# Kernel optimization log

Hardware: AMD Instinct MI355X
Metric: run time of the kernel (lower is better)

The kernel has to match this reference:

```python
import jax, jax.numpy as jnp
from jax import lax

D_MODEL = 1024
BATCH = 8
SEQ = 4096
DEPTH = 4

GRID_W = 64
CTX_LEN = 256
HEAD_DIM = 64
MIX_WIDTH = D_MODEL
CONV_WIDTH_A = D_MODEL // 4
RWKV_WIDTH = 3 * D_MODEL // 8
LRU_WIDTH = MIX_WIDTH - CONV_WIDTH_A - RWKV_WIDTH
RWKV_HEADS = RWKV_WIDTH // HEAD_DIM
LRU_BLOCKS = LRU_WIDTH // HEAD_DIM
W_LORA = 64
A_LORA = 64
G_LORA = 128
RWKV_COLS = 3 * RWKV_WIDTH + W_LORA + A_LORA + G_LORA
IN_COLS = 3 * CONV_WIDTH_A + RWKV_COLS + 2 * LRU_WIDTH
D_FF = 2816
LRU_C = 8.0
LRU_CONV = 4
NORM_EPS = 1e-6
GN_EPS = 64e-5


def rmsnorm(x, g):
    xf = x.astype(jnp.float32)
    y = xf * lax.rsqrt(jnp.mean(xf * xf, axis=-1, keepdims=True) + NORM_EPS)
    return (y * g.astype(jnp.float32)).astype(x.dtype)


def adaln(cvec, w, b):
    return jnp.split(jax.nn.silu(cvec) @ w + b, 9, axis=-1)


def modulate(h, shift, scale):
    return h * (1.0 + scale) + shift


def macaron_ffn(s, m, g, w_gu, w_down):
    h = modulate(rmsnorm(s, g), m[0], m[1])
    gate, up = jnp.split(h @ w_gu, 2, axis=-1)
    return s + 0.5 * m[2] * ((jax.nn.silu(gate) * up) @ w_down)


def shift_seq(u, o):
    if o == 0:
        return u
    t_len = u.shape[-2]
    pad = [(0, 0)] * u.ndim
    if o > 0:
        pad[-2] = (0, o)
        return jnp.pad(u, pad)[..., o:o + t_len, :]
    pad[-2] = (-o, 0)
    return jnp.pad(u, pad)[..., :t_len, :]


def dwconv(u, w, offsets):
    out = w[0] * shift_seq(u, offsets[0])
    for j in range(1, len(offsets)):
        out = out + w[j] * shift_seq(u, offsets[j])
    return out


def to_col_major(t, rows):
    b, s, ch = t.shape
    return t.reshape(b, rows, GRID_W, ch).transpose(0, 2, 1, 3).reshape(b, s, ch)


def from_col_major(t, rows):
    b, s, ch = t.shape
    return t.reshape(b, GRID_W, rows, ch).transpose(0, 2, 1, 3).reshape(b, s, ch)


def short_conv_mixer(p, conv_w, line_len):
    bg, cg, xin = jnp.split(p, 3, axis=-1)
    u = cg * xin
    b, t_len, ch = u.shape
    u = u.reshape(b, t_len // line_len, line_len, ch)
    y = dwconv(u, conv_w, (-1, 0, 1)).reshape(b, t_len, ch)
    return bg * y


def rwkv_scan(s0, r, w, k, v, kk, a, reverse):
    def step(s, inp):
        r_t, w_t, k_t, v_t, kk_t, a_t = inp
        sa = jnp.einsum('bhvk,bhk->bhv', s, -kk_t)
        s = (s * w_t[:, :, None, :] + sa[..., None] * (kk_t * a_t)[:, :, None, :]
             + v_t[..., None] * k_t[:, :, None, :])
        return s, jnp.einsum('bhvk,bhk->bhv', s, r_t)
    xs = tuple(jnp.moveaxis(t, 1, 0) for t in (r, w, k, v, kk, a))
    s_fin, y = lax.scan(step, s0, xs, reverse=reverse)
    return s_fin, jnp.moveaxis(y, 0, 1)


def rwkv_mixer(p, mu, w0, w2, a0, a2, g2, k_k, k_a, r_k, lnx_g, lnx_b, init):
    dt = p.dtype
    bsz, t_len, _ = p.shape
    R = RWKV_WIDTH
    p = p + mu[0] * (shift_seq(p, -1) - p) + mu[1] * (shift_seq(p, 1) - p)
    r, k, v, dw, da, dg = jnp.split(p, [R, 2 * R, 3 * R, 3 * R + W_LORA, 3 * R + W_LORA + A_LORA], axis=-1)

    def heads(t):
        return t.astype(jnp.float32).reshape(bsz, t_len, RWKV_HEADS, HEAD_DIM)

    g = jax.nn.sigmoid(dg) @ g2
    kk = heads(k * k_k)
    kk = kk * lax.rsqrt(jnp.sum(kk * kk, axis=-1, keepdims=True) + 1e-12)
    rh, vh = heads(r), heads(v)
    rk = r_k.astype(jnp.float32).reshape(RWKV_HEADS, HEAD_DIM)
    tw = jnp.tanh(dw)
    ys, bonuses, finals = [], [], []
    for d in range(2):
        w_log = -jax.nn.softplus(-(w0[d] + tw @ w2[d]).astype(jnp.float32)) - 0.5
        decay = jnp.exp(-jnp.exp(w_log))
        a = jax.nn.sigmoid(a0[d] + da @ a2[d])
        kd = heads(k * (1.0 + (a - 1.0) * k_a))
        s_fin, y = rwkv_scan(init[d], rh, heads(decay), kd, vh, kk, heads(a), reverse=(d == 1))
        ys.append(y)
        bonuses.append(jnp.sum(rh * kd * rk, axis=-1, keepdims=True) * vh)
        finals.append(s_fin)
    y_sum = ys[0] + ys[1]
    mean = jnp.mean(y_sum, axis=-1, keepdims=True)
    var = jnp.mean(jnp.square(y_sum - mean), axis=-1, keepdims=True)
    gn = ((y_sum - mean) * lax.rsqrt(var + GN_EPS)).reshape(bsz, t_len, R) * lnx_g + lnx_b
    out = (gn + (bonuses[0] + bonuses[1]).reshape(bsz, t_len, R)) * g
    return out.astype(dt), (finals[0], finals[1])


def block_diag(u, w):
    b, t_len, _ = u.shape
    ub = u.reshape(b, t_len, LRU_BLOCKS, HEAD_DIM)
    return jnp.einsum('btni,nij->btnj', ub, w).reshape(b, t_len, LRU_WIDTH)


def _lru_combine(e1, e2):
    a1, b1 = e1
    a2, b2 = e2
    return a1 * a2, a2 * b1 + b2


def rglru_mixer(p, conv_w, conv_b, w_r, b_r, w_i, b_i, lam, init):
    dt = p.dtype
    xr, gr = jnp.split(p, 2, axis=-1)
    hs, finals = [], []
    for d, offs in enumerate(((-3, -2, -1, 0), (0, 1, 2, 3))):
        u = dwconv(xr, conv_w[d], offs) + conv_b[d]
        rg = jax.nn.sigmoid(block_diag(u, w_r[d]) + b_r[d])
        ig = jax.nn.sigmoid(block_diag(u, w_i[d]) + b_i[d])
        log_a = -LRU_C * (jax.nn.softplus(-lam[d]) * rg).astype(jnp.float32)
        a = jnp.exp(log_a)
        bterm = jnp.sqrt(-jnp.expm1(2.0 * log_a)) * (ig * u).astype(jnp.float32)
        a_cum, h = lax.associative_scan(_lru_combine, (a, bterm), reverse=(d == 1), axis=1)
        h = h + a_cum * init[d][:, None, :]
        hs.append(h)
        finals.append(h[:, -1] if d == 0 else h[:, 0])
    out = jax.nn.gelu(gr) * (hs[0] + hs[1]).astype(dt)
    return out, (finals[0], finals[1])


def token_mixers(p, line_len, conv_a, rwkv_params, lru_params, rwkv_init, lru_init):
    pa, pb, pc = jnp.split(p, [3 * CONV_WIDTH_A, 3 * CONV_WIDTH_A + RWKV_COLS], axis=-1)
    ya = short_conv_mixer(pa, conv_a, line_len)
    yb, rwkv_fin = rwkv_mixer(pb, *rwkv_params, rwkv_init)
    yc, lru_fin = rglru_mixer(pc, *lru_params, lru_init)
    return jnp.concatenate([ya, yb, yc], axis=-1), rwkv_fin, lru_fin


def setup_inputs(seed: int = 0) -> dict:
    key = jax.random.key(seed)
    ks = iter(jax.random.split(key, 48))
    L, D, R, LW = DEPTH, D_MODEL, RWKV_WIDTH, LRU_WIDTH

    def nrm(shape, scale):
        return jax.random.normal(next(ks), shape, jnp.float32) * scale

    def uni(shape, lo, hi):
        return jax.random.uniform(next(ks), shape, jnp.float32, lo, hi)

    lam_a = uni((L, 2, LW), 0.9, 0.999)
    return {
        'x': nrm((BATCH, SEQ, D), 1.0),
        'c': nrm((BATCH, D), 1.0),
        'ctx': nrm((BATCH, CTX_LEN, D), 1.0),
        'c_ctx': nrm((D,), 1.0),
        'w_mod': nrm((L, D, 9 * D), 0.5 * D ** -0.5),
        'b_mod': nrm((L, 9 * D), 0.01),
        'g_ffn1': 1.0 + nrm((L, D), 0.05),
        'w_gu1': nrm((L, D, 2 * D_FF), D ** -0.5),
        'w_down1': nrm((L, D_FF, D), D_FF ** -0.5),
        'g_mix': 1.0 + nrm((L, D), 0.05),
        'w_in': nrm((L, D, IN_COLS), D ** -0.5),
        'conv_a': nrm((L, 3, CONV_WIDTH_A), 3 ** -0.5),
        'rwkv_mu': uni((L, 2, RWKV_COLS), 0.0, 0.5),
        'rwkv_w0': uni((L, 2, R), -4.0, 1.0),
        'rwkv_w2': nrm((L, 2, W_LORA, R), 0.5 * W_LORA ** -0.5),
        'rwkv_a0': nrm((L, 2, R), 0.5),
        'rwkv_a2': nrm((L, 2, A_LORA, R), 0.5 * A_LORA ** -0.5),
        'rwkv_g2': nrm((L, G_LORA, R), G_LORA ** -0.5),
        'rwkv_kk': 0.85 + nrm((L, R), 0.05),
        'rwkv_ka': 1.0 + nrm((L, R), 0.05),
        'rwkv_rk': nrm((L, R), 0.1),
        'rwkv_lnx_g': 1.0 + nrm((L, R), 0.05),
        'rwkv_lnx_b': nrm((L, R), 0.01),
        'lru_conv_w': nrm((L, 2, LRU_CONV, LW), LRU_CONV ** -0.5),
        'lru_conv_b': nrm((L, 2, LW), 0.01),
        'lru_w_r': nrm((L, 2, LRU_BLOCKS, HEAD_DIM, HEAD_DIM), HEAD_DIM ** -0.5),
        'lru_b_r': nrm((L, 2, LW), 0.01),
        'lru_w_i': nrm((L, 2, LRU_BLOCKS, HEAD_DIM, HEAD_DIM), HEAD_DIM ** -0.5),
        'lru_b_i': nrm((L, 2, LW), 0.01),
        'lru_lam': jnp.log(lam_a) - jnp.log1p(-lam_a),
        'w_out': nrm((L, MIX_WIDTH, D), MIX_WIDTH ** -0.5),
        'g_ffn2': 1.0 + nrm((L, D), 0.05),
        'w_gu2': nrm((L, D, 2 * D_FF), D ** -0.5),
        'w_down2': nrm((L, D_FF, D), D_FF ** -0.5),
        'g_final': 1.0 + nrm((D,), 0.05),
    }


def reference(x, c, ctx, c_ctx, w_mod, b_mod, g_ffn1, w_gu1, w_down1, g_mix, w_in, conv_a,
              rwkv_mu, rwkv_w0, rwkv_w2, rwkv_a0, rwkv_a2, rwkv_g2, rwkv_kk, rwkv_ka, rwkv_rk,
              rwkv_lnx_g, rwkv_lnx_b, lru_conv_w, lru_conv_b, lru_w_r, lru_b_r, lru_w_i, lru_b_i,
              lru_lam, w_out, g_ffn2, w_gu2, w_down2, g_final):
    bsz = x.shape[0]
    rows = x.shape[1] // GRID_W
    s_ctx = ctx
    for l in range(DEPTH):
        last = l == DEPTH - 1
        m_lat = [t[:, None, :] for t in adaln(c, w_mod[l], b_mod[l])]
        m_ctx = adaln(c_ctx, w_mod[l], b_mod[l])
        x = macaron_ffn(x, m_lat[0:3], g_ffn1[l], w_gu1[l], w_down1[l])
        s_ctx = macaron_ffn(s_ctx, m_ctx[0:3], g_ffn1[l], w_gu1[l], w_down1[l])
        p_ctx = modulate(rmsnorm(s_ctx, g_mix[l]), m_ctx[3], m_ctx[4]) @ w_in[l]
        p_lat = modulate(rmsnorm(x, g_mix[l]), m_lat[3], m_lat[4]) @ w_in[l]
        col_major = l % 2 == 1
        if col_major:
            p_lat = to_col_major(p_lat, rows)
        line_len = rows if col_major else GRID_W
        rwkv_p = (rwkv_mu[l], rwkv_w0[l], rwkv_w2[l], rwkv_a0[l], rwkv_a2[l], rwkv_g2[l],
                  rwkv_kk[l], rwkv_ka[l], rwkv_rk[l], rwkv_lnx_g[l], rwkv_lnx_b[l])
        lru_p = (lru_conv_w[l], lru_conv_b[l], lru_w_r[l], lru_b_r[l], lru_w_i[l], lru_b_i[l], lru_lam[l])
        rwkv_zero = jnp.zeros((bsz, RWKV_HEADS, HEAD_DIM, HEAD_DIM), jnp.float32)
        lru_zero = jnp.zeros((bsz, LRU_WIDTH), jnp.float32)
        y_ctx, rwkv_fin, lru_fin = token_mixers(p_ctx, s_ctx.shape[1], conv_a[l], rwkv_p, lru_p,
                                                (rwkv_zero, rwkv_zero), (lru_zero, lru_zero))
        y_lat, _, _ = token_mixers(p_lat, line_len, conv_a[l], rwkv_p, lru_p, rwkv_fin, lru_fin)
        if col_major:
            y_lat = from_col_major(y_lat, rows)
        x = x + m_lat[5] * (y_lat @ w_out[l])
        x = macaron_ffn(x, m_lat[6:9], g_ffn2[l], w_gu2[l], w_down2[l])
        if not last:
            s_ctx = s_ctx + m_ctx[5] * (y_ctx @ w_out[l])
            s_ctx = macaron_ffn(s_ctx, m_ctx[6:9], g_ffn2[l], w_gu2[l], w_down2[l])
    return rmsnorm(x, g_final)
```

## Files before the change

### kernel.hip

```cpp
#include <hip/hip_runtime.h>
#include <hip/hip_cooperative_groups.h>
#include <cstdio>
#include <cstdint>
namespace cg = cooperative_groups;
namespace pg8 {
#define PG8_LAS __attribute__((address_space(3)))
typedef unsigned short bf16_t;
typedef short bf16x8 __attribute__((ext_vector_type(8)));
typedef float f32x4 __attribute__((ext_vector_type(4)));
typedef unsigned u32x4 __attribute__((ext_vector_type(4)));
constexpr int BM = 256, BK = 64, HALF = 128, HTB = HALF * BK * 2  , STAGE_BYTES = 8 * HTB, NXCD = 8, WGM = 8;

__host__ __device__ __forceinline__ int lds_byte(int r, int c) { const int st = (r >> 4) * 2 + (c >> 5), rr = r & 15, cc = c & 31, ob = rr * 64 + cc * 2; return st * 1024 + (ob ^ (((ob >> 9) & 1) << 5)); }
__host__ __device__ __forceinline__ void stage_rc(int b, int& R, int& C) { const int st = b / 1024, sb = b % 1024, swz = sb ^ (((sb >> 9) & 1) << 5); R = (st >> 1) * 16 + swz / 64; C = (st & 1) * 32 + (swz % 64) / 2; }
__host__ __device__ __forceinline__ int perm32(int rho) { const int n = rho >> 4, i = rho & 15; return 8 * (i >> 2) + 4 * n + (i & 3); }

struct Unit { int pm, pn; };
struct Gemm { const bf16_t* A; const bf16_t* Bt; int M, N, K; };

struct StaticOrder {
    int nM, nN, nwg, G, c;
    __host__ __device__ void init(int M, int N, int G_, int c_) { nM = M / BM; nN = N / BM; nwg = nM * nN; G = G_; c = c_; }
    __host__ __device__ bool next(int i, Unit& u) const {
        const long L = (long)i * G + c; if (L >= nwg) return false;
// ... 117 lines not shown
#undef PG8_STAGE
#undef PG8_LDA
#undef PG8_LDB
#undef PG8_MMA
#undef PG8_WAIT_V
#undef PG8_WAIT_L
#undef PG8_BAR
#undef PG8_SCHED
}
}
#define LAS __attribute__((address_space(3)))
typedef unsigned short bf16;
typedef unsigned v4u __attribute__((ext_vector_type(4)));
typedef unsigned v2u __attribute__((ext_vector_type(2)));
typedef float f32x4 __attribute__((ext_vector_type(4)));
typedef float f32x2 __attribute__((ext_vector_type(2)));

constexpr int D = 1024, NB = 8, SEQ = 4096, CTX = 256, DEPTH = 4, DFF = 2816;
constexpr int MLAT = NB * SEQ, MCTX = NB * CTX, MTOT = MLAT + MCTX;
constexpr int INC = 2944, INCP = 3072;
constexpr int RW = 384, LW = 384, RC = 1408;
constexpr int QLEN = CTX + SEQ;
constexpr int PC_BG = 0, PC_CG = 256, PC_XIN = 512, PC_RW = 768, PC_XR = 2176, PC_GR = 2560;
constexpr int PC_Y = 768;
constexpr int PC_G = 1536;
constexpr int LORA_N = 2048, LORA_K = 256;
constexpr int NWAVES = 8, NTHR = 512;
constexpr int LDS_BYTES = 147456;

constexpr size_t MiB = 1u << 20;
constexpr size_t WS_BAR = 1536 * 1024, WS_BAR_BYTES = 16384;
constexpr size_t WS_MODS = 0, WS_XRCTX = 2 * MiB, WS_WT = 10 * MiB, WS_H = 52 * MiB, WS_A = 120 * MiB, WS_B = 324 * MiB;
constexpr size_t SC_ELEMS = (size_t)NB * QLEN * RW;
constexpr size_t WS_END = WS_B + 9 * SC_ELEMS * 2 + (size_t)NB * QLEN * 128 * 2;
static_assert(WS_END <= 600 * MiB, "workspace map");
static_assert(WS_A + (size_t)MTOT * INCP * 2 <= WS_B, "P fits");
constexpr size_t WT_GU1 = 0, WT_DOWN1 = WT_GU1 + (size_t)2 * DFF * D, WT_IN = WT_DOWN1 + (size_t)D * DFF, WT_OUT = WT_IN + (size_t)INCP * D,
                 WT_GU2 = WT_OUT + (size_t)D * D, WT_DOWN2 = WT_GU2 + (size_t)2 * DFF * D, WT_TOTAL = WT_DOWN2 + (size_t)D * DFF;
constexpr size_t WT_LORA = WT_TOTAL;
static_assert(WS_WT + (WT_TOTAL + (size_t)LORA_N * LORA_K) * 2 <= WS_H, "weights fit");
constexpr size_t HB_AP = 0, HB_KT = (size_t)MTOT * LORA_K * 2;
static_assert(HB_KT + (size_t)MTOT * RW * 2 <= WS_A - WS_H, "H region overlay");

enum { I_X = 0, I_C, I_CTX, I_CCTX, I_WMOD, I_BMOD, I_GFFN1, I_WGU1, I_WDOWN1, I_GMIX, I_WIN, I_CONVA, I_MU, I_W0, I_W2, I_A0, I_A2, I_G2, I_KK, I_KA, I_RK,
       I_LNG, I_LNB, I_LCW, I_LCB, I_LWR, I_LBR, I_LWI, I_LBI, I_LAM, I_WOUT, I_GFFN2, I_WGU2, I_WDOWN2, I_GFINAL, N_IN };

struct Args { const float* in[N_IN]; float* out; unsigned char* ws; int ph_lo, ph_hi; };
typedef const __attribute__((address_space(4))) Args* CArgsP;

__device__ __forceinline__ float bf2f(unsigned h) { return __builtin_bit_cast(float, h << 16); }
__device__ __forceinline__ unsigned f2bf(float f) { unsigned u = __builtin_bit_cast(unsigned, f); return (u + 0x7fffu + ((u >> 16) & 1u)) >> 16; }
__device__ __forceinline__ unsigned pk2(float lo, float hi) { unsigned r; asm("v_cvt_pk_bf16_f32 %0, %1, %2" : "=v"(r) : "v"(lo), "v"(hi)); return r; }
__device__ __forceinline__ void unpack8(v4u p, float* o) {
    o[0] = __builtin_bit_cast(float, p.x << 16); o[1] = __builtin_bit_cast(float, p.x & 0xffff0000u);
    o[2] = __builtin_bit_cast(float, p.y << 16); o[3] = __builtin_bit_cast(float, p.y & 0xffff0000u);
    o[4] = __builtin_bit_cast(float, p.z << 16); o[5] = __builtin_bit_cast(float, p.z & 0xffff0000u);
    o[6] = __builtin_bit_cast(float, p.w << 16); o[7] = __builtin_bit_cast(float, p.w & 0xffff0000u);
}
__device__ __forceinline__ v4u pack8(const float* v) { v4u o; o.x = pk2(v[0], v[1]); o.y = pk2(v[2], v[3]); o.z = pk2(v[4], v[5]); o.w = pk2(v[6], v[7]); return o; }
template <int CTRL> __device__ __forceinline__ float dppf(float v) { return __builtin_bit_cast(float, __builtin_amdgcn_update_dpp(0, __builtin_bit_cast(int, v), CTRL, 0xF, 0xF, true)); }
__device__ __forceinline__ float wave_sum(float v) {
    v += dppf<0xB1>(v); v += dppf<0x4E>(v); v += dppf<0x141>(v); v += dppf<0x140>(v);
    const float a = __builtin_bit_cast(float, __builtin_amdgcn_readlane(__builtin_bit_cast(int, v), 0)), b = __builtin_bit_cast(float, __builtin_amdgcn_readlane(__builtin_bit_cast(int, v), 16));
    const float c = __builtin_bit_cast(float, __builtin_amdgcn_readlane(__builtin_bit_cast(int, v), 32)), d = __builtin_bit_cast(float, __builtin_amdgcn_readlane(__builtin_bit_cast(int, v), 48));
    return (a + b) + (c + d);
}
__device__ __forceinline__ float sigmoidf_(float x) { return __builtin_amdgcn_rcpf(1.0f + __expf(-x)); }
__device__ __forceinline__ float siluf_(float x) { return x * __builtin_amdgcn_rcpf(1.0f + __expf(-x)); }
__device__ __forceinline__ float softplusf_(float z) { return fmaxf(z, 0.f) + log1pf(__expf(-fabsf(z))); }
__device__ __forceinline__ float tanh_fast(float x) { const float e = __expf(2.0f * fminf(fmaxf(x, -15.f), 15.f)); return 1.0f - 2.0f * __builtin_amdgcn_rcpf(e + 1.0f); }
__device__ __forceinline__ float gelu_tanh(float x) { const float u = 0.7978845608028654f * (x + 0.044715f * x * x * x); return 0.5f * x * (1.0f + tanh_fast(u)); }
__device__ __forceinline__ float reduce16(float x) { x += dppf<0xB1>(x); x += dppf<0x4E>(x); x += dppf<0x141>(x); x += dppf<0x140>(x); return x; }
__device__ __forceinline__ float reduce8(float x) { x += dppf<0xB1>(x); x += dppf<0x4E>(x); x += dppf<0x141>(x); return x; }
__device__ __forceinline__ int row_of(int b, int q, int odd) {
    if (q < CTX) return MLAT + b * CTX + q;
    const int s = q - CTX; const int t = odd ? (((s & 63) << 6) | (s >> 6)) : s;
    return b * SEQ + t;
}

struct EpiSwiGLU {
    static constexpr bool PERM = true, AFTER_DRAIN = false;
    bf16* O;
    __device__ __forceinline__ void operator()(const pg8::f32x4 (&acc)[2][2][4][2], const pg8::Unit& u, int wr, int wc, int fr, int fq) const {
        const int row0 = u.pm * 256 + wr * 64 + fr, col0 = u.pn * 128 + wc * 32 + 8 * fq;
#pragma unroll
        for (int ai = 0; ai < 2; ++ai)
#pragma unroll
            for (int m = 0; m < 4; ++m) {
                float o[8];
#pragma unroll
                for (int n = 0; n < 2; ++n)
#pragma unroll
                    for (int j = 0; j < 4; ++j) { const float g = acc[ai][0][m][n][j], up = acc[ai][1][m][n][j]; o[n * 4 + j] = siluf_(g) * up; }
                *(v4u*)(O + (size_t)(row0 + ai * 128 + m * 16) * DFF + col0) = pack8(o);
            }
    }
};
struct EpiP {
    static constexpr bool PERM = true, AFTER_DRAIN = false;
    bf16* O; int ldc;
    __device__ __forceinline__ void operator()(const pg8::f32x4 (&acc)[2][2][4][2], const pg8::Unit& u, int wr, int wc, int fr, int fq) const {
        const int row0 = u.pm * 256 + wr * 64 + fr, col0 = u.pn * 256 + wc * 32 + 8 * fq;
#pragma unroll
        for (int ai = 0; ai < 2; ++ai)
// ... 56 lines not shown
                        for (int j = 0; j < 4; ++j) v[n * 4 + j] = acc[ai][bj][m][n][j];
                    if (kind < 2) {
                        const f32x4 q0 = *(const f32x4*)(w0 + kind * 384 + c), q1 = *(const f32x4*)(w0 + kind * 384 + c + 4);
                        const float p0[8] = {q0.x, q0.y, q0.z, q0.w, q1.x, q1.y, q1.z, q1.w};
#pragma unroll
                        for (int e = 0; e < 8; ++e) { const float wl = p0[e] + v[e];
                            v[e] = 1.0f - __expf(-0.6065306597126334f * sigmoidf_(wl)); }
                        *(v4u*)(scb + (size_t)(7 + kind) * SC_ELEMS + (size_t)pos * RW + c) = pack8(v);
                    } else if (kind < 4) {
                        const f32x4 q0 = *(const f32x4*)(a0 + (kind - 2) * 384 + c), q1 = *(const f32x4*)(a0 + (kind - 2) * 384 + c + 4);
                        const float p0[8] = {q0.x, q0.y, q0.z, q0.w, q1.x, q1.y, q1.z, q1.w};
#pragma unroll
                        for (int e = 0; e < 8; ++e) v[e] = sigmoidf_(p0[e] + v[e]);
                        {   float kkv[8]; unpack8(*(const v4u*)(kk + (size_t)pos * RW + c), kkv);
#pragma unroll
                            for (int e = 0; e < 8; ++e) kkv[e] *= v[e];
                            *(v4u*)(scb + (size_t)(5 + kind - 2) * SC_ELEMS + (size_t)pos * RW + c) = pack8(kkv); }
                        {   float kv[8]; unpack8(*(const v4u*)(kt + (size_t)pos * RW + c), kv);
                            const f32x4 r0 = *(const f32x4*)(ka + c), r1 = *(const f32x4*)(ka + c + 4);
                            const float p1[8] = {r0.x, r0.y, r0.z, r0.w, r1.x, r1.y, r1.z, r1.w};
#pragma unroll
                            for (int e = 0; e < 8; ++e) kv[e] *= (1.0f + (v[e] - 1.0f) * p1[e]);
                            *(v4u*)(scb + (size_t)(3 + kind - 2) * SC_ELEMS + (size_t)pos * RW + c) = pack8(kv); }
                    } else {
                        const int b = pos / QLEN, q = pos - b * QLEN;
                        *(v4u*)(P + (size_t)row_of(b, q, odd) * INCP + PC_G + c) = pack8(v);
                    }
                    asm volatile("" ::: "memory");
                }
        }
    }
};
struct WS {
    float* mods; float* xrctx; bf16* wt; bf16* H; bf16* P; bf16* ACT;
    bf16 *scb, *sc_r, *sc_v, *sc_kk, *dgs;
};
__device__ __forceinline__ WS make_ws(unsigned char* ws) {
    WS w; w.mods = (float*)(ws + WS_MODS); w.xrctx = (float*)(ws + WS_XRCTX); w.wt = (bf16*)(ws + WS_WT); w.H = (bf16*)(ws + WS_H); w.P = (bf16*)(ws + WS_A); w.ACT = (bf16*)(ws + WS_A);
    bf16* b = (bf16*)(ws + WS_B);
    w.scb = b; w.sc_r = b; w.sc_v = b + SC_ELEMS; w.sc_kk = b + 2 * SC_ELEMS; w.dgs = b + 9 * SC_ELEMS;
    return w;
}

__device__ __forceinline__ void mods_phase(const int bx, const int G, CArgsP A, const WS& W, LAS unsigned char* lds, int tid, int lane, int wave) {
    LAS float* sl = (LAS float*)lds;
    LAS float* part = sl + 9 * 1024;
    const float* c = A->in[I_C]; const float* cctx = A->in[I_CCTX];
    for (int i = tid; i < 9216; i += NTHR) { const int r = i >> 10, k = i & 1023; const float v = r < 8 ? c[r * 1024 + k] : cctx[k]; sl[i] = siluf_(v); }
    __syncthreads();
    for (int item = bx; item < 288; item += G) {
        const int l = item / 72, cgp = item % 72;
        const float* Wp = A->in[I_WMOD] + (size_t)l * 1024 * 9216 + cgp * 128 + lane * 2;
        float acc[9][2];
#pragma unroll
        for (int r = 0; r < 9; ++r) { acc[r][0] = 0.f; acc[r][1] = 0.f; }
#pragma unroll 8
        for (int kk = 0; kk < 128; ++kk) {
            const int k = wave * 128 + kk;
            const f32x2 w = *(const f32x2*)(Wp + (size_t)k * 9216);
#pragma unroll
            for (int r = 0; r < 9; ++r) { const float s = sl[r * 1024 + k]; acc[r][0] += s * w.x; acc[r][1] += s * w.y; }
        }
#pragma unroll
        for (int r = 0; r < 9; ++r) { part[(wave * 9 + r) * 128 + lane * 2] = acc[r][0]; part[(wave * 9 + r) * 128 + lane * 2 + 1] = acc[r][1]; }
        __syncthreads();
        for (int o = tid; o < 1152; o += NTHR) {
            const int r = o >> 7, cc = o & 127; float s = A->in[I_BMOD][l * 9216 + cgp * 128 + cc];
#pragma unroll
            for (int w8 = 0; w8 < 8; ++w8) s += part[(w8 * 9 + r) * 128 + cc];
            W.mods[(size_t)(l * 9 + r) * 9216 + cgp * 128 + cc] = s;
        }
        __syncthreads();
    }
}

__device__ __forceinline__ void transpose_item(const float* Wsrc, int K, int N, bf16* WT, int kb, int n0, int drow0, LAS float* scr, int lane) {
    const int k0 = 64 * kb;
    float tv[32];
#pragma unroll
    for (int i = 0; i < 32; ++i) tv[i] = Wsrc[(size_t)(k0 + 2 * i + (lane >> 5)) * N + n0 + (lane & 31)];
#pragma unroll
    for (int i = 0; i < 32; ++i) scr[(2 * i + (lane >> 5)) * 33 + (lane & 31)] = tv[i];
    asm volatile("s_waitcnt lgkmcnt(0)" ::: "memory");
    const int c = lane & 7;
#pragma unroll
    for (int j = 0; j < 4; ++j) { const int n = (lane >> 3) + 8 * j; const LAS float* s = scr + (8 * c) * 33 + n;
        v4u o; o.x = pk2(s[0 * 33], s[1 * 33]); o.y = pk2(s[2 * 33], s[3 * 33]); o.z = pk2(s[4 * 33], s[5 * 33]); o.w = pk2(s[6 * 33], s[7 * 33]);
        *(v4u*)(WT + (size_t)(drow0 + n) * K + k0 + 8 * c) = o; }
    asm volatile("s_waitcnt lgkmcnt(0)" ::: "memory");
}
__device__ __forceinline__ int gu_drow(int n0) { return n0 < DFF ? 256 * (n0 >> 7) + (n0 & 127) : 256 * ((n0 - DFF) >> 7) + 128 + ((n0 - DFF) & 127); }
__device__ __forceinline__ void convert_phase(const int bx, const int G, CArgsP A, const WS& W, int l, LAS unsigned char* lds, int lane, int wave) {
    LAS float* scr = (LAS float*)(lds + wave * 16384);
    const int gw = bx * NWAVES + wave, NGW = G * NWAVES;
    constexpr int I_GU = (D / 64) * (2 * DFF / 32), I_DN = (DFF / 64) * (D / 32), I_IN = (D / 64) * (INC / 32), I_OUT = (D / 64) * (D / 32);
    constexpr int NITEMS = 2 * I_GU + 2 * I_DN + I_IN + I_OUT;
    for (int it = gw; it < NITEMS; it += NGW) {
        int r = it;
        if (r < I_GU) { const int nblk = 2 * DFF / 32, kb = r / nblk, n0 = (r % nblk) * 32; transpose_item(A->in[I_WGU1] + (size_t)l * D * 2 * DFF, D, 2 * DFF, W.wt + WT_GU1, kb, n0, gu_drow(n0), scr, lane); continue; } r -= I_GU;
        if (r < I_GU) { const int nblk = 2 * DFF / 32, kb = r / nblk, n0 = (r % nblk) * 32; transpose_item(A->in[I_WGU2] + (size_t)l * D * 2 * DFF, D, 2 * DFF, W.wt + WT_GU2, kb, n0, gu_drow(n0), scr, lane); continue; } r -= I_GU;
        if (r < I_DN) { const int nblk = D / 32, kb = r / nblk, n0 = (r % nblk) * 32; transpose_item(A->in[I_WDOWN1] + (size_t)l * DFF * D, DFF, D, W.wt + WT_DOWN1, kb, n0, n0, scr, lane); continue; } r -= I_DN;
        if (r < I_DN) { const int nblk = D / 32, kb = r / nblk, n0 = (r % nblk) * 32; transpose_item(A->in[I_WDOWN2] + (size_t)l * DFF * D, DFF, D, W.wt + WT_DOWN2, kb, n0, n0, scr, lane); continue; } r -= I_DN;
        if (r < I_IN) { const int nblk = INC / 32, kb = r / nblk, n0 = (r % nblk) * 32; transpose_item(A->in[I_WIN] + (size_t)l * D * INC, D, INC, W.wt + WT_IN, kb, n0, n0, scr, lane); continue; } r -= I_IN;
        { const int nblk = D / 32, kb = r / nblk, n0 = (r % nblk) * 32; transpose_item(A->in[I_WOUT] + (size_t)l * D * D, D, D, W.wt + WT_OUT, kb, n0, n0, scr, lane); }
    }
    for (int idx = (bx * NWAVES + wave) * 64 + lane; idx < LORA_N * LORA_K; idx += G * NTHR) {
        const int n = idx % LORA_N, k = idx / LORA_N, kind = n / 384, c = n - kind * 384;
        float v = 0.f;
        if (kind < 2) { if (k < 64) v = A->in[I_W2][((size_t)(l * 2 + kind) * 64 + k) * RW + c]; }
        else if (kind < 4) { if (k >= 64 && k < 128) v = A->in[I_A2][((size_t)(l * 2 + kind - 2) * 64 + (k - 64)) * RW + c]; }
        else if (kind == 4) { if (k >= 128) v = A->in[I_G2][((size_t)l * 128 + (k - 128)) * RW + c]; }
        W.wt[WT_LORA + (size_t)n * LORA_K + k] = (bf16)f2bf(v);
    }
}

__device__ __forceinline__ void norm_phase(const int bx, const int G, const float* lat, const float* ctxp, const float* g, const float* mods_l, int ishift, int iscale, bf16* H, int nrows, int lane, int wave) {
    const int gw = bx * NWAVES + wave, NGW = G * NWAVES;
    for (int r0 = gw; r0 < nrows; r0 += 2 * NGW) {
        const int r1 = r0 + NGW < nrows ? r0 + NGW : r0;
        const float* xa = r0 < MLAT ? lat + (size_t)r0 * D : ctxp + (size_t)(r0 - MLAT) * D;
        const float* xb = r1 < MLAT ? lat + (size_t)r1 * D : ctxp + (size_t)(r1 - MLAT) * D;
        f32x4 va[4], vb[4]; float sa = 0.f, sb = 0.f;
#pragma unroll
        for (int j = 0; j < 4; ++j) { va[j] = *(const f32x4*)(xa + (lane + 64 * j) * 4); vb[j] = *(const f32x4*)(xb + (lane + 64 * j) * 4); }
#pragma unroll
        for (int j = 0; j < 4; ++j) { sa += (va[j].x * va[j].x + va[j].y * va[j].y) + (va[j].z * va[j].z + va[j].w * va[j].w); sb += (vb[j].x * vb[j].x + vb[j].y * vb[j].y) + (vb[j].z * vb[j].z + vb[j].w * vb[j].w); }
        sa = wave_sum(sa); sb = wave_sum(sb);
        const float rsa = rsqrtf(sa * (1.0f / D) + 1e-6f), rsb = rsqrtf(sb * (1.0f / D) + 1e-6f);
        const int ba = r0 < MLAT ? (r0 >> 12) : 8, bb = r1 < MLAT ? (r1 >> 12) : 8;
        const float* sha = mods_l + (size_t)ba * 9216 + ishift * 1024; const float* sca = mods_l + (size_t)ba * 9216 + iscale * 1024;
        const float* shb = mods_l + (size_t)bb * 9216 + ishift * 1024; const float* scb2 = mods_l + (size_t)bb * 9216 + iscale * 1024;
#pragma unroll
        for (int j = 0; j < 4; ++j) {
            const int col = (lane + 64 * j) * 4;
            const f32x4 gg = *(const f32x4*)(g + col);
            { const f32x4 s4 = *(const f32x4*)(sha + col), c4 = *(const f32x4*)(sca + col); const f32x4 h = (va[j] * rsa) * gg * (c4 + 1.0f) + s4;
              v2u o; o.x = pk2(h.x, h.y); o.y = pk2(h.z, h.w); *(v2u*)(H + (size_t)r0 * D + col) = o; }
            if (r1 != r0) { const f32x4 s4 = *(const f32x4*)(shb + col), c4 = *(const f32x4*)(scb2 + col); const f32x4 h = (vb[j] * rsb) * gg * (c4 + 1.0f) + s4;
              v2u o; o.x = pk2(h.x, h.y); o.y = pk2(h.z, h.w); *(v2u*)(H + (size_t)r1 * D + col) = o; }
        }
    }
}
__device__ __forceinline__ void final_norm_phase(const int bx, const int G, float* xo, const float* g, int lane, int wave) {
    const int gw = bx * NWAVES + wave, NGW = G * NWAVES;
    for (int r0 = gw; r0 < MLAT; r0 += 2 * NGW) {
// ... 73 lines not shown
#pragma unroll
            for (int e = 0; e < 8; ++e) kv[e] *= rn;
            *(v4u*)(W.sc_kk + ((size_t)b * QLEN + q0 + i) * RW + c) = pack8(kv);
        }
        __syncthreads();
    }
}

__device__ __forceinline__ int q_of_step(int n, int d) { return d == 0 ? n : (n < CTX ? CTX - 1 - n : QLEN + CTX - 1 - n); }
constexpr int RCH = 32, RNCH = QLEN / RCH;
__device__ __forceinline__ void rwkv_scan_phase(const WS& W, int l, int blk, LAS unsigned char* lds, int tid, int lane, int wave) {
    const int item = blk >> 1, half = blk & 1;
    const int b = item / 12, rem = item % 12, h = rem >> 1, d = rem & 1, odd = l & 1;
    LAS float* buf = (LAS float*)lds;
    LAS float* ybuf = buf + 2 * RCH * 384;
    const bf16* s_omw = W.scb + (size_t)(7 + d) * SC_ELEMS; const bf16* s_b = W.scb + (size_t)(5 + d) * SC_ELEMS; const bf16* s_kd = W.scb + (size_t)(3 + d) * SC_ELEMS;
    const int rg = lane >> 4, j = lane & 15, rlA = (wave & 3) * 8 + rg, rlB = rlA + 4, rowA = half * 32 + rlA, rowB = half * 32 + rlB;
    v4u pre[3];
#define RW_LOAD(c) do { _Pragma("unroll") for (int jj = 0; jj < 3; ++jj) { const int p = tid + NTHR * jj, i = p / 48, r48 = p % 48, vec = r48 >> 3, part = r48 & 7; \
        const int q = q_of_step((c) * RCH + i, d); const size_t pos = (size_t)b * QLEN + q; \
        const bf16* base = vec == 0 ? s_omw : vec == 1 ? s_b : vec == 2 ? s_kd : vec == 3 ? W.sc_kk : vec == 4 ? W.sc_r : W.sc_v; \
        pre[jj] = *(const v4u*)(base + pos * RW + h * 64 + part * 8); } } while (0)
#define RW_STORE(c) do { _Pragma("unroll") for (int jj = 0; jj < 3; ++jj) { const int p = tid + NTHR * jj, i = p / 48, r48 = p % 48, vec = r48 >> 3, part = r48 & 7; \
        float f[8]; unpack8(pre[jj], f); if (vec == 0) { _Pragma("unroll") for (int e = 0; e < 8; ++e) f[e] = 1.0f - f[e]; } \
        LAS float* dst = buf + (((c) & 1) * RCH + i) * 384 + vec * 64 + part * 8; \
        *(LAS f32x4*)dst = (f32x4){f[0], f[1], f[2], f[3]}; *(LAS f32x4*)(dst + 4) = (f32x4){f[4], f[5], f[6], f[7]}; } } while (0)
    f32x2 SA0 = (f32x2){0.f, 0.f}, SA1 = SA0, SB0 = SA0, SB1 = SA0;
    RW_LOAD(0); RW_STORE(0);
    __syncthreads();
    for (int c = 0; c < RNCH; ++c) {
        if (c + 1 < RNCH) RW_LOAD(c + 1);
        const LAS float* cur = buf + (c & 1) * RCH * 384;
        if (wave < 4) {
        float ykA, ykB;
#define RW_LD(X, i_) do { const int ii_ = (i_) < RCH ? (i_) : RCH - 1; const LAS f32x4* bp_ = (const LAS f32x4*)(cur + ii_ * 384 + j * 4); \
        X##w = bp_[0]; X##b = bp_[16]; X##d = bp_[32]; X##k = bp_[48]; X##r = bp_[64]; X##va = cur[ii_ * 384 + 320 + rowA]; X##vb = cur[ii_ * 384 + 320 + rowB]; } while (0)
#define RW_CP(X, s_) do { \
        const f32x2 k0_ = (f32x2){X##k.x, X##k.y}, k1_ = (f32x2){X##k.z, X##k.w}; \
        const f32x2 ta_ = SA0 * k0_ + SA1 * k1_, tb_ = SB0 * k0_ + SB1 * k1_; \
        const float saA_ = -reduce16(ta_.x + ta_.y), saB_ = -reduce16(tb_.x + tb_.y); \
        const f32x2 w0_ = (f32x2){X##w.x, X##w.y}, w1_ = (f32x2){X##w.z, X##w.w}, b0_ = (f32x2){X##b.x, X##b.y}, b1_ = (f32x2){X##b.z, X##b.w}, d0_ = (f32x2){X##d.x, X##d.y}, d1_ = (f32x2){X##d.z, X##d.w}; \
        const f32x2 va2_ = (f32x2){X##va, X##va}, vb2_ = (f32x2){X##vb, X##vb}, sa2_ = (f32x2){saA_, saA_}, sb2_ = (f32x2){saB_, saB_}; \
        SA0 = SA0 * w0_ + va2_ * d0_ + sa2_ * b0_; SA1 = SA1 * w1_ + va2_ * d1_ + sa2_ * b1_; \
        SB0 = SB0 * w0_ + vb2_ * d0_ + sb2_ * b0_; SB1 = SB1 * w1_ + vb2_ * d1_ + sb2_ * b1_; \
        const f32x2 r0_ = (f32x2){X##r.x, X##r.y}, r1_ = (f32x2){X##r.z, X##r.w}; \
        const f32x2 ya_ = SA0 * r0_ + SA1 * r1_, yb_ = SB0 * r0_ + SB1 * r1_; \
        const float yA_ = reduce16(ya_.x + ya_.y), yB_ = reduce16(yb_.x + yb_.y); \
        ykA = ((s_) == j) ? yA_ : ykA; ykB = ((s_) == j) ? yB_ : ykB; } while (0)
        f32x4 Aw, Ab, Ad, Ak, Ar, Bw, Bb, Bd, Bk, Br; float Ava, Avb, Bva, Bvb;
        RW_LD(A, 0);
#pragma unroll 1
        for (int g = 0; g < 2; ++g) {
            ykA = 0.f; ykB = 0.f;
#pragma unroll
            for (int s2 = 0; s2 < 16; s2 += 2) {
                const int i = g * 16 + s2;
                RW_LD(B, i + 1);
                __builtin_amdgcn_sched_barrier(0);
                RW_CP(A, s2);
                __builtin_amdgcn_sched_barrier(0);
                RW_LD(A, i + 2);
                __builtin_amdgcn_sched_barrier(0);
                RW_CP(B, s2 + 1);
                __builtin_amdgcn_sched_barrier(0);
            }
            ybuf[(g * 16 + j) * 32 + rlA] = ykA; ybuf[(g * 16 + j) * 32 + rlB] = ykB;
        }
#undef RW_LD
#undef RW_CP
        }
        __syncthreads();
        if (tid < 256) {
            const int i = tid >> 3, r4 = (tid & 7) * 4;
            const int q = q_of_step(c * RCH + i, d);
            const f32x4 yv = *(const LAS f32x4*)(ybuf + i * 32 + r4);
            v2u o; o.x = pk2(yv.x, yv.y); o.y = pk2(yv.z, yv.w);
            *(v2u*)(W.P + (size_t)row_of(b, q, odd) * INCP + PC_Y + d * RW + h * 64 + half * 32 + r4) = o;
        }
        if (c + 1 < RNCH) RW_STORE(c + 1);
        __syncthreads();
    }
#undef RW_LOAD
#undef RW_STORE
}

__device__ __forceinline__ void lru_scan_phase(CArgsP A, const WS& W, int l, int idx, LAS unsigned char* lds, int tid, int lane, int wave) {
    const int b = idx / 6, n = idx % 6, odd = l & 1;
    LAS float* gs = (LAS float*)lds;
    LAS float* xs = gs;
    LAS float* us = gs + 4 * 4096;
    LAS bf16* ub = (LAS bf16*)(us + 2 * 4096);
    const int c = tid & 63;
    float cw[2][4], cb[2], sp[2];
#pragma unroll
    for (int dd = 0; dd < 2; ++dd) {
#pragma unroll
        for (int jj = 0; jj < 4; ++jj) cw[dd][jj] = A->in[I_LCW][((size_t)(l * 2 + dd) * 4 + jj) * LW + n * 64 + c];
        cb[dd] = A->in[I_LCB][(l * 2 + dd) * LW + n * 64 + c];
// ... 189 lines not shown
            if (og + 1u == (tg + 1u) * nx) xb_add(&bar[XB_TOPGEN], 1u);
            else XB_SPIN(xb_ld(&bar[XB_TOPGEN]) == tg, bar);
            __builtin_amdgcn_fence(__ATOMIC_ACQUIRE, "agent");
            xb_add(&bar[XB_XGEN(b.x)], 1u);
            asm volatile("s_waitcnt vmcnt(0)" ::: "memory");
        } else {
            XB_SPIN(xb_ld(&bar[XB_XGEN(b.x)]) == gen, bar);
            __builtin_amdgcn_fence(__ATOMIC_ACQUIRE, "agent");
            asm volatile("s_waitcnt vmcnt(0)" ::: "memory");
        }
    }
    __syncthreads();
}

constexpr int PH_PER_LAYER = 13, N_PHASES = 1 + DEPTH * PH_PER_LAYER + 1;
__global__ void __launch_bounds__(NTHR, 2) fwd_megakernel(Args A0) {
    extern __shared__ __attribute__((aligned(16))) unsigned char lds_raw[];
    LAS unsigned char* lds = (LAS unsigned char*)lds_raw;
    cg::grid_group grid = cg::this_grid();
    const int ph_lo = A0.ph_lo, ph_hi = A0.ph_hi;
    volatile LAS unsigned* bst = (volatile LAS unsigned*)(lds + 131072);
    if (threadIdx.x < 2) bst[threadIdx.x] = 0u;
    __syncthreads();
    const XcdBarrier xbar = xcd_barrier_post((unsigned*)(A0.ws + WS_BAR), bst);
    const int wave0 = __builtin_amdgcn_readfirstlane((int)threadIdx.x >> 6);
    bool rep_done = false; (void)rep_done;
    for (int ph = ph_lo; ph < ph_hi; ++ph) {
        CArgsP A = (CArgsP)__builtin_amdgcn_kernarg_segment_ptr();
        asm volatile("" : "+s"(A) :: "memory");
        int G = gridDim.x, bx = blockIdx.x, wave = wave0;
        asm volatile("" : "+s"(G), "+s"(bx), "+s"(wave));
#define IDS() int lane; asm volatile("v_mbcnt_lo_u32_b32 %0, -1, 0\n\tv_mbcnt_hi_u32_b32 %0, -1, %0" : "=v"(lane)); const int tid = wave * 64 + lane; (void)tid
        const WS W = make_ws(A->ws);
        if (ph == 0) { IDS(); mods_phase(bx, G, A, W, lds, tid, lane, wave); convert_phase(bx, G, A, W, 0, lds, lane, wave); }
        else if (ph == N_PHASES - 1) { IDS(); final_norm_phase(bx, G, A->out, A->in[I_GFINAL], lane, wave); }
        else {
            const int l = (ph - 1) / PH_PER_LAYER, s = (ph - 1) % PH_PER_LAYER; const bool last = (l == DEPTH - 1);
            const float* mods_l = W.mods + (size_t)l * 9 * 9216;
            const float* xlat = A->out; const float* xctx = W.xrctx;
            if (s == 0) { IDS();
                if (l > 0) convert_phase(bx, G, A, W, l, lds, lane, wave);
                norm_phase(bx, G, l == 0 ? A->in[I_X] : xlat, l == 0 ? A->in[I_CTX] : xctx, A->in[I_GFFN1] + l * D, mods_l, 0, 1, W.H, MTOT, lane, wave);
            } else if (s == 1 || s == 11) { IDS();
                pg8::Gemm g{W.H, W.wt + (s == 1 ? WT_GU1 : WT_GU2), (s == 11 && last) ? MLAT : MTOT, 2 * DFF, D}; pg8::StaticOrder S; S.init(g.M, g.N, G, bx);
                EpiSwiGLU E{W.ACT};
                pg8::gemm_phase<EpiSwiGLU, pg8::StaticOrder, true, true>(lds, g, S, E, tid);
            } else if (s == 2 || s == 9 || s == 12) { IDS();
                pg8::Gemm g{s == 9 ? W.H : W.ACT, W.wt + (s == 2 ? WT_DOWN1 : s == 9 ? WT_OUT : WT_DOWN2), (s != 2 && last) ? MLAT : MTOT, D, s == 9 ? D : DFF};
                pg8::StaticOrder S; S.init(g.M, g.N, G, bx);
                const bool first = (l == 0 && s == 2);
                EpiResid E{first ? A->in[I_X] : xlat, first ? A->in[I_CTX] : xctx, A->out, W.xrctx, mods_l + (s == 2 ? 2 : s == 9 ? 5 : 8) * 1024, s == 9 ? 1.0f : 0.5f};
                pg8::gemm_phase<EpiResid, pg8::StaticOrder, true, true>(lds, g, S, E, tid);
            } else if (s == 3) { IDS();
                norm_phase(bx, G, xlat, xctx, A->in[I_GMIX] + l * D, mods_l, 3, 4, W.H, MTOT, lane, wave);
            } else if (s == 4) { IDS();
                pg8::Gemm g{W.H, W.wt + WT_IN, MTOT, INCP, D}; pg8::StaticOrder S; S.init(g.M, g.N, G, bx);
                EpiP E{W.P, INCP};
                pg8::gemm_phase<EpiP, pg8::StaticOrder, true, true>(lds, g, S, E, tid);
            } else if (s == 5) { IDS();
                pre_phase(bx, G, A, W, l, lds, tid, lane, wave);
            } else if (s == 6) { IDS();
                int Kl = LORA_K, Nl = LORA_N; asm volatile("" : "+s"(Kl), "+s"(Nl));
                pg8::Gemm g{(const bf16*)((const unsigned char*)W.H + HB_AP), W.wt + WT_LORA, MTOT, Nl, Kl}; pg8::StaticOrder S; S.init(g.M, g.N, G, bx);
                EpiLora E{A->in[I_W0] + l * 2 * RW, A->in[I_A0] + l * 2 * RW, A->in[I_KA] + l * RW, (const bf16*)((const unsigned char*)W.H + HB_KT), W.sc_kk, W.scb, W.P, l & 1};
                pg8::gemm_phase<EpiLora, pg8::StaticOrder, true, true>(lds, g, S, E, tid);
            } else if (s == 7) { IDS();
                for (int u = bx; u < 240; u += G) {
                    if (u < 192) rwkv_scan_phase(W, l, u, lds, tid, lane, wave); else lru_scan_phase(A, W, l, u - 192, lds, tid, lane, wave);
                    __syncthreads();
                }
            } else if (s == 8) { IDS();
                post_phase(bx, G, A, W, l, lds, tid, lane, wave);
            } else if (s == 10) { IDS();
                norm_phase(bx, G, xlat, xctx, A->in[I_GFFN2] + l * D, mods_l, 6, 7, W.H, last ? MLAT : MTOT, lane, wave);
            }
        }
#ifdef PROBE_REP_S
        if (ph > 0 && ph < N_PHASES - 1 && ((ph - 1) % PH_PER_LAYER) == PROBE_REP_S && !rep_done) { rep_done = true; grid.sync(); --ph; continue; }
        rep_done = false;
#endif
        if (ph + 1 < ph_hi) { if (ph == ph_lo) grid.sync(); else xcd_barrier(xbar); }
    }
}

#ifndef MK_MULTI
#define MK_MULTI 0
#endif
extern "C" void kernel_launch(void* const* d_in, const int* in_sizes, int n_in, void* d_out, int out_size, void* d_ws, size_t ws_size, hipStream_t stream) {
    static int grid = 0;
    if (grid == 0) {
        if (n_in != N_IN || out_size != MLAT * D || ws_size < WS_END) { fprintf(stderr, "kernel_launch: unexpected shapes (n_in %d out %d ws %zu)\n", n_in, out_size, ws_size); grid = -1; return; }
        int dev = 0, cus = 0, per_cu = 0;
        (void)hipGetDevice(&dev); (void)hipDeviceGetAttribute(&cus, hipDeviceAttributeMultiprocessorCount, dev);
        if (hipFuncSetAttribute((const void*)fwd_megakernel, hipFuncAttributeMaxDynamicSharedMemorySize, LDS_BYTES) != hipSuccess) { fprintf(stderr, "kernel_launch: hipFuncSetAttribute failed\n"); grid = -1; return; }
        if (hipOccupancyMaxActiveBlocksPerMultiprocessor(&per_cu, (const void*)fwd_megakernel, NTHR, LDS_BYTES) != hipSuccess || per_cu < 1) { fprintf(stderr, "kernel_launch: occupancy query says %d\n", per_cu); per_cu = 1; }
        (void)hipGetLastError();
        grid = cus * 1;
        if (grid <= 0) grid = 256;
    }
    if (grid < 0) return;
    if (hipMemsetAsync((unsigned char*)d_ws + WS_BAR, 0, WS_BAR_BYTES, stream) != hipSuccess) { fprintf(stderr, "kernel_launch: memset of the barrier words failed\n"); return; }
    Args a{};
// ... 12 lines not shown
```

Before: 11.02 ms.

## Double-buffer converted weights and prefetch next layer during scan phase; defer scan reductions

Adds a second converted-weight buffer so the next layer's weight transpose/convert runs inside the scan phase on blocks left idle (those beyond the 240 scan units), instead of at the start of each layer. Layers alternate between the two buffers. The RWKV scan also replaces per-step 16-lane reductions with a butterfly reduce-scatter done once per group. This hides the conversion cost behind the latency-bound scan, at the price of 42 MiB more workspace. If the grid has 240 or fewer blocks, the conversion runs after the scan with no overlap.

After: 10.68 ms. 3.0% less time.

```diff
diff --git a/kernel.hip b/kernel.hip
--- a/kernel.hip
+++ b/kernel.hip
@@ -173,7 +173,8 @@
 constexpr size_t WS_BAR = 1536 * 1024, WS_BAR_BYTES = 16384;
 constexpr size_t WS_MODS = 0, WS_XRCTX = 2 * MiB, WS_WT = 10 * MiB, WS_H = 52 * MiB, WS_A = 120 * MiB, WS_B = 324 * MiB;
 constexpr size_t SC_ELEMS = (size_t)NB * QLEN * RW;
-constexpr size_t WS_END = WS_B + 9 * SC_ELEMS * 2 + (size_t)NB * QLEN * 128 * 2;
+constexpr size_t WS_WT2 = WS_B + 9 * SC_ELEMS * 2;
+constexpr size_t WS_END = WS_WT2 + 42 * MiB;
 static_assert(WS_END <= 600 * MiB, "workspace map");
 static_assert(WS_A + (size_t)MTOT * INCP * 2 <= WS_B, "P fits");
 constexpr size_t WT_GU1 = 0, WT_DOWN1 = WT_GU1 + (size_t)2 * DFF * D, WT_IN = WT_DOWN1 + (size_t)D * DFF, WT_OUT = WT_IN + (size_t)INCP * D,
@@ -211,6 +212,17 @@
 __device__ __forceinline__ float softplusf_(float z) { return fmaxf(z, 0.f) + log1pf(__expf(-fabsf(z))); }
 __device__ __forceinline__ float tanh_fast(float x) { const float e = __expf(2.0f * fminf(fmaxf(x, -15.f), 15.f)); return 1.0f - 2.0f * __builtin_amdgcn_rcpf(e + 1.0f); }
 __device__ __forceinline__ float gelu_tanh(float x) { const float u = 0.7978845608028654f * (x + 0.044715f * x * x * x); return 0.5f * x * (1.0f + tanh_fast(u)); }
+__device__ __forceinline__ float rscatter16(const float (&v)[16], int j) {
+    const bool b1 = (j & 8) != 0, b2 = (j & 4) != 0, b3 = (j & 2) != 0, b4 = (j & 1) != 0;
+    float a[8], c[4], d[2];
+#pragma unroll
+    for (int k = 0; k < 8; ++k) { const float keep = b1 ? v[k + 8] : v[k], send = b1 ? v[k] : v[k + 8]; a[k] = keep + dppf<0x140>(send); }
+#pragma unroll
+    for (int k = 0; k < 4; ++k) { const float keep = b2 ? a[k + 4] : a[k], send = b2 ? a[k] : a[k + 4]; c[k] = keep + dppf<0x141>(send); }
+#pragma unroll
+    for (int k = 0; k < 2; ++k) { const float keep = b3 ? c[k + 2] : c[k], send = b3 ? c[k] : c[k + 2]; d[k] = keep + dppf<0x4E>(send); }
+    { const float keep = b4 ? d[1] : d[0], send = b4 ? d[0] : d[1]; return keep + dppf<0xB1>(send); }
+}
 __device__ __forceinline__ float reduce16(float x) { x += dppf<0xB1>(x); x += dppf<0x4E>(x); x += dppf<0x141>(x); x += dppf<0x140>(x); return x; }
 __device__ __forceinline__ float reduce8(float x) { x += dppf<0xB1>(x); x += dppf<0x4E>(x); x += dppf<0x141>(x); return x; }
 __device__ __forceinline__ int row_of(int b, int q, int odd) {
@@ -333,11 +345,11 @@
     }
 };
 struct WS {
-    float* mods; float* xrctx; bf16* wt; bf16* H; bf16* P; bf16* ACT;
+    float* mods; float* xrctx; bf16* wt; bf16* wt2; bf16* H; bf16* P; bf16* ACT;
     bf16 *scb, *sc_r, *sc_v, *sc_kk, *dgs;
 };
 __device__ __forceinline__ WS make_ws(unsigned char* ws) {
-    WS w; w.mods = (float*)(ws + WS_MODS); w.xrctx = (float*)(ws + WS_XRCTX); w.wt = (bf16*)(ws + WS_WT); w.H = (bf16*)(ws + WS_H); w.P = (bf16*)(ws + WS_A); w.ACT = (bf16*)(ws + WS_A);
+    WS w; w.mods = (float*)(ws + WS_MODS); w.xrctx = (float*)(ws + WS_XRCTX); w.wt = (bf16*)(ws + WS_WT); w.wt2 = (bf16*)(ws + WS_WT2); w.H = (bf16*)(ws + WS_H); w.P = (bf16*)(ws + WS_A); w.ACT = (bf16*)(ws + WS_A);
     bf16* b = (bf16*)(ws + WS_B);
     w.scb = b; w.sc_r = b; w.sc_v = b + SC_ELEMS; w.sc_kk = b + 2 * SC_ELEMS; w.dgs = b + 9 * SC_ELEMS;
     return w;
@@ -391,19 +403,19 @@
     asm volatile("s_waitcnt lgkmcnt(0)" ::: "memory");
 }
 __device__ __forceinline__ int gu_drow(int n0) { return n0 < DFF ? 256 * (n0 >> 7) + (n0 & 127) : 256 * ((n0 - DFF) >> 7) + 128 + ((n0 - DFF) & 127); }
-__device__ __forceinline__ void convert_phase(const int bx, const int G, CArgsP A, const WS& W, int l, LAS unsigned char* lds, int lane, int wave) {
+__device__ __forceinline__ void convert_phase(const int bx, const int G, CArgsP A, bf16* wtd, int l, LAS unsigned char* lds, int lane, int wave) {
     LAS float* scr = (LAS float*)(lds + wave * 16384);
     const int gw = bx * NWAVES + wave, NGW = G * NWAVES;
     constexpr int I_GU = (D / 64) * (2 * DFF / 32), I_DN = (DFF / 64) * (D / 32), I_IN = (D / 64) * (INC / 32), I_OUT = (D / 64) * (D / 32);
     constexpr int NITEMS = 2 * I_GU + 2 * I_DN + I_IN + I_OUT;
     for (int it = gw; it < NITEMS; it += NGW) {
         int r = it;
-        if (r < I_GU) { const int nblk = 2 * DFF / 32, kb = r / nblk, n0 = (r % nblk) * 32; transpose_item(A->in[I_WGU1] + (size_t)l * D * 2 * DFF, D, 2 * DFF, W.wt + WT_GU1, kb, n0, gu_drow(n0), scr, lane); continue; } r -= I_GU;
-        if (r < I_GU) { const int nblk = 2 * DFF / 32, kb = r / nblk, n0 = (r % nblk) * 32; transpose_item(A->in[I_WGU2] + (size_t)l * D * 2 * DFF, D, 2 * DFF, W.wt + WT_GU2, kb, n0, gu_drow(n0), scr, lane); continue; } r -= I_GU;
-        if (r < I_DN) { const int nblk = D / 32, kb = r / nblk, n0 = (r % nblk) * 32; transpose_item(A->in[I_WDOWN1] + (size_t)l * DFF * D, DFF, D, W.wt + WT_DOWN1, kb, n0, n0, scr, lane); continue; } r -= I_DN;
-        if (r < I_DN) { const int nblk = D / 32, kb = r / nblk, n0 = (r % nblk) * 32; transpose_item(A->in[I_WDOWN2] + (size_t)l * DFF * D, DFF, D, W.wt + WT_DOWN2, kb, n0, n0, scr, lane); continue; } r -= I_DN;
-        if (r < I_IN) { const int nblk = INC / 32, kb = r / nblk, n0 = (r % nblk) * 32; transpose_item(A->in[I_WIN] + (size_t)l * D * INC, D, INC, W.wt + WT_IN, kb, n0, n0, scr, lane); continue; } r -= I_IN;
-        { const int nblk = D / 32, kb = r / nblk, n0 = (r % nblk) * 32; transpose_item(A->in[I_WOUT] + (size_t)l * D * D, D, D, W.wt + WT_OUT, kb, n0, n0, scr, lane); }
+        if (r < I_GU) { const int nblk = 2 * DFF / 32, kb = r / nblk, n0 = (r % nblk) * 32; transpose_item(A->in[I_WGU1] + (size_t)l * D * 2 * DFF, D, 2 * DFF, wtd + WT_GU1, kb, n0, gu_drow(n0), scr, lane); continue; } r -= I_GU;
+        if (r < I_GU) { const int nblk = 2 * DFF / 32, kb = r / nblk, n0 = (r % nblk) * 32; transpose_item(A->in[I_WGU2] + (size_t)l * D * 2 * DFF, D, 2 * DFF, wtd + WT_GU2, kb, n0, gu_drow(n0), scr, lane); continue; } r -= I_GU;
+        if (r < I_DN) { const int nblk = D / 32, kb = r / nblk, n0 = (r % nblk) * 32; transpose_item(A->in[I_WDOWN1] + (size_t)l * DFF * D, DFF, D, wtd + WT_DOWN1, kb, n0, n0, scr, lane); continue; } r -= I_DN;
+        if (r < I_DN) { const int nblk = D / 32, kb = r / nblk, n0 = (r % nblk) * 32; transpose_item(A->in[I_WDOWN2] + (size_t)l * DFF * D, DFF, D, wtd + WT_DOWN2, kb, n0, n0, scr, lane); continue; } r -= I_DN;
+        if (r < I_IN) { const int nblk = INC / 32, kb = r / nblk, n0 = (r % nblk) * 32; transpose_item(A->in[I_WIN] + (size_t)l * D * INC, D, INC, wtd + WT_IN, kb, n0, n0, scr, lane); continue; } r -= I_IN;
+        { const int nblk = D / 32, kb = r / nblk, n0 = (r % nblk) * 32; transpose_item(A->in[I_WOUT] + (size_t)l * D * D, D, D, wtd + WT_OUT, kb, n0, n0, scr, lane); }
     }
     for (int idx = (bx * NWAVES + wave) * 64 + lane; idx < LORA_N * LORA_K; idx += G * NTHR) {
         const int n = idx % LORA_N, k = idx / LORA_N, kind = n / 384, c = n - kind * 384;
@@ -411,7 +423,7 @@
         if (kind < 2) { if (k < 64) v = A->in[I_W2][((size_t)(l * 2 + kind) * 64 + k) * RW + c]; }
         else if (kind < 4) { if (k >= 64 && k < 128) v = A->in[I_A2][((size_t)(l * 2 + kind - 2) * 64 + (k - 64)) * RW + c]; }
         else if (kind == 4) { if (k >= 128) v = A->in[I_G2][((size_t)l * 128 + (k - 128)) * RW + c]; }
-        W.wt[WT_LORA + (size_t)n * LORA_K + k] = (bf16)f2bf(v);
+        wtd[WT_LORA + (size_t)n * LORA_K + k] = (bf16)f2bf(v);
     }
 }
 
@@ -551,7 +563,7 @@
         if (c + 1 < RNCH) RW_LOAD(c + 1);
         const LAS float* cur = buf + (c & 1) * RCH * 384;
         if (wave < 4) {
-        float ykA, ykB;
+        float ykA, ykB, ypA[16], ypB[16];
 #define RW_LD(X, i_) do { const int ii_ = (i_) < RCH ? (i_) : RCH - 1; const LAS f32x4* bp_ = (const LAS f32x4*)(cur + ii_ * 384 + j * 4); \
         X##w = bp_[0]; X##b = bp_[16]; X##d = bp_[32]; X##k = bp_[48]; X##r = bp_[64]; X##va = cur[ii_ * 384 + 320 + rowA]; X##vb = cur[ii_ * 384 + 320 + rowB]; } while (0)
 #define RW_CP(X, s_) do { \
@@ -564,8 +576,7 @@
         SB0 = SB0 * w0_ + vb2_ * d0_ + sb2_ * b0_; SB1 = SB1 * w1_ + vb2_ * d1_ + sb2_ * b1_; \
         const f32x2 r0_ = (f32x2){X##r.x, X##r.y}, r1_ = (f32x2){X##r.z, X##r.w}; \
         const f32x2 ya_ = SA0 * r0_ + SA1 * r1_, yb_ = SB0 * r0_ + SB1 * r1_; \
-        const float yA_ = reduce16(ya_.x + ya_.y), yB_ = reduce16(yb_.x + yb_.y); \
-        ykA = ((s_) == j) ? yA_ : ykA; ykB = ((s_) == j) ? yB_ : ykB; } while (0)
+        ypA[s_] = ya_.x + ya_.y; ypB[s_] = yb_.x + yb_.y; } while (0)
         f32x4 Aw, Ab, Ad, Ak, Ar, Bw, Bb, Bd, Bk, Br; float Ava, Avb, Bva, Bvb;
         RW_LD(A, 0);
 #pragma unroll 1
@@ -583,6 +594,7 @@
                 RW_CP(B, s2 + 1);
                 __builtin_amdgcn_sched_barrier(0);
             }
+            ykA = rscatter16(ypA, j); ykB = rscatter16(ypB, j);
             ybuf[(g * 16 + j) * 32 + rlA] = ykA; ybuf[(g * 16 + j) * 32 + rlB] = ykB;
         }
 #undef RW_LD
@@ -838,21 +850,21 @@
         asm volatile("" : "+s"(G), "+s"(bx), "+s"(wave));
 #define IDS() int lane; asm volatile("v_mbcnt_lo_u32_b32 %0, -1, 0\n\tv_mbcnt_hi_u32_b32 %0, -1, %0" : "=v"(lane)); const int tid = wave * 64 + lane; (void)tid
         const WS W = make_ws(A->ws);
-        if (ph == 0) { IDS(); mods_phase(bx, G, A, W, lds, tid, lane, wave); convert_phase(bx, G, A, W, 0, lds, lane, wave); }
+        if (ph == 0) { IDS(); mods_phase(bx, G, A, W, lds, tid, lane, wave); convert_phase(bx, G, A, W.wt, 0, lds, lane, wave); }
         else if (ph == N_PHASES - 1) { IDS(); final_norm_phase(bx, G, A->out, A->in[I_GFINAL], lane, wave); }
         else {
             const int l = (ph - 1) / PH_PER_LAYER, s = (ph - 1) % PH_PER_LAYER; const bool last = (l == DEPTH - 1);
             const float* mods_l = W.mods + (size_t)l * 9 * 9216;
+            const bf16* WTL = (l & 1) ? W.wt2 : W.wt;
             const float* xlat = A->out; const float* xctx = W.xrctx;
             if (s == 0) { IDS();
-                if (l > 0) convert_phase(bx, G, A, W, l, lds, lane, wave);
                 norm_phase(bx, G, l == 0 ? A->in[I_X] : xlat, l == 0 ? A->in[I_CTX] : xctx, A->in[I_GFFN1] + l * D, mods_l, 0, 1, W.H, MTOT, lane, wave);
             } else if (s == 1 || s == 11) { IDS();
-                pg8::Gemm g{W.H, W.wt + (s == 1 ? WT_GU1 : WT_GU2), (s == 11 && last) ? MLAT : MTOT, 2 * DFF, D}; pg8::StaticOrder S; S.init(g.M, g.N, G, bx);
+                pg8::Gemm g{W.H, WTL + (s == 1 ? WT_GU1 : WT_GU2), (s == 11 && last) ? MLAT : MTOT, 2 * DFF, D}; pg8::StaticOrder S; S.init(g.M, g.N, G, bx);
                 EpiSwiGLU E{W.ACT};
                 pg8::gemm_phase<EpiSwiGLU, pg8::StaticOrder, true, true>(lds, g, S, E, tid);
             } else if (s == 2 || s == 9 || s == 12) { IDS();
-                pg8::Gemm g{s == 9 ? W.H : W.ACT, W.wt + (s == 2 ? WT_DOWN1 : s == 9 ? WT_OUT : WT_DOWN2), (s != 2 && last) ? MLAT : MTOT, D, s == 9 ? D : DFF};
+                pg8::Gemm g{s == 9 ? W.H : W.ACT, WTL + (s == 2 ? WT_DOWN1 : s == 9 ? WT_OUT : WT_DOWN2), (s != 2 && last) ? MLAT : MTOT, D, s == 9 ? D : DFF};
                 pg8::StaticOrder S; S.init(g.M, g.N, G, bx);
                 const bool first = (l == 0 && s == 2);
                 EpiResid E{first ? A->in[I_X] : xlat, first ? A->in[I_CTX] : xctx, A->out, W.xrctx, mods_l + (s == 2 ? 2 : s == 9 ? 5 : 8) * 1024, s == 9 ? 1.0f : 0.5f};
@@ -860,20 +872,24 @@
             } else if (s == 3) { IDS();
                 norm_phase(bx, G, xlat, xctx, A->in[I_GMIX] + l * D, mods_l, 3, 4, W.H, MTOT, lane, wave);
             } else if (s == 4) { IDS();
-                pg8::Gemm g{W.H, W.wt + WT_IN, MTOT, INCP, D}; pg8::StaticOrder S; S.init(g.M, g.N, G, bx);
+                pg8::Gemm g{W.H, WTL + WT_IN, MTOT, INCP, D}; pg8::StaticOrder S; S.init(g.M, g.N, G, bx);
                 EpiP E{W.P, INCP};
                 pg8::gemm_phase<EpiP, pg8::StaticOrder, true, true>(lds, g, S, E, tid);
             } else if (s == 5) { IDS();
                 pre_phase(bx, G, A, W, l, lds, tid, lane, wave);
             } else if (s == 6) { IDS();
                 int Kl = LORA_K, Nl = LORA_N; asm volatile("" : "+s"(Kl), "+s"(Nl));
-                pg8::Gemm g{(const bf16*)((const unsigned char*)W.H + HB_AP), W.wt + WT_LORA, MTOT, Nl, Kl}; pg8::StaticOrder S; S.init(g.M, g.N, G, bx);
+                pg8::Gemm g{(const bf16*)((const unsigned char*)W.H + HB_AP), WTL + WT_LORA, MTOT, Nl, Kl}; pg8::StaticOrder S; S.init(g.M, g.N, G, bx);
                 EpiLora E{A->in[I_W0] + l * 2 * RW, A->in[I_A0] + l * 2 * RW, A->in[I_KA] + l * RW, (const bf16*)((const unsigned char*)W.H + HB_KT), W.sc_kk, W.scb, W.P, l & 1};
                 pg8::gemm_phase<EpiLora, pg8::StaticOrder, true, true>(lds, g, S, E, tid);
             } else if (s == 7) { IDS();
                 for (int u = bx; u < 240; u += G) {
                     if (u < 192) rwkv_scan_phase(W, l, u, lds, tid, lane, wave); else lru_scan_phase(A, W, l, u - 192, lds, tid, lane, wave);
                     __syncthreads();
+                }
+                if (!last) {
+                    if (G > 240) { if (bx >= 240) convert_phase(bx - 240, G - 240, A, ((l + 1) & 1) ? W.wt2 : W.wt, l + 1, lds, lane, wave); }
+                    else convert_phase(bx, G, A, ((l + 1) & 1) ? W.wt2 : W.wt, l + 1, lds, lane, wave);
                 }
             } else if (s == 8) { IDS();
                 post_phase(bx, G, A, W, l, lds, tid, lane, wave);
```
